# Kernel optimization log

Hardware: AMD Instinct MI355X
Metric: run time of the kernel (lower is better)

The kernel has to match this reference:

```python
"""Two consecutive layers of a hybrid diffusion / flow-matching backbone over latent tokens.

Inputs:
  x      (BATCH, SEQ, D_MODEL)      noisy latent tokens (flattened GRID_W-wide latent grid)
  c      (BATCH, D_MODEL)           per-sample conditioning vector (timestep + pooled condition)
  ctx    (BATCH, CTX_LEN, D_MODEL)  context tokens (un-noised prefix of the same trunk)
  c_ctx  (D_MODEL,)                 learned constant conditioning vector for context tokens
  plus all learned parameters (per-layer stacks).
Output:
  (BATCH, SEQ, D_MODEL) latent stream after DEPTH layers.

Layer i uses token mixer (i mod 2): 0 = chunked gMLP spatial-gating MLP, 1 = windowed
grouped-query attention with per-head sink logits and 2-D axial rotary positions. Every
layer is followed by a ConvGLU channel mixer. Sub-layers use sandwich RMSNorm with adaLN
shift/scale before the mixer and an adaLN gate on the post-norm residual branch.
"""
import jax, jax.numpy as jnp
from jax import lax

D_MODEL = 1024
BATCH = 8
SEQ = 4096
DEPTH = 2

GRID_W = 64
CTX_LEN = 256
N_MIXERS = 2
EPS = 1e-6
CHUNK = 128
A_WIDTH = 2 * D_MODEL
A_GROUPS = 8
A_GROUP_DIM = A_WIDTH // A_GROUPS
HEAD_DIM = 64
N_HEADS = D_MODEL // HEAD_DIM
N_KV_HEADS = 4
Q_PER_KV = N_HEADS // N_KV_HEADS
WINDOW = 128
BLOCK = 128
ROPE_THETA = 10000.0
N_FREQ = HEAD_DIM // 4
QKV_DIM = (N_HEADS + 2 * N_KV_HEADS) * HEAD_DIM
FFN_DIM = 2816
CONV_W = 3
N_LAYERS_A = (DEPTH + 1) // 2
N_LAYERS_B = DEPTH // 2


def rms_norm(x, g):
    xf = x.astype(jnp.float32)
    y = xf * lax.rsqrt(jnp.mean(xf * xf, axis=-1, keepdims=True) + EPS)
    return (y * g.astype(jnp.float32)).astype(x.dtype)


def layer_norm(x, g, b):
    xf = x.astype(jnp.float32)
    mu = jnp.mean(xf, axis=-1, keepdims=True)
    var = jnp.mean(jnp.square(xf - mu), axis=-1, keepdims=True)
    y = (xf - mu) * lax.rsqrt(var + EPS)
    return (y * g.astype(jnp.float32) + b.astype(jnp.float32)).astype(x.dtype)


def modulate(h, shift, scale):
    return h * (1 + scale) + shift


def chunk_mlp(h, w_in, ln_g, ln_b, w_s, b_s, w_out):
    """gMLP spatial gating within 128-position chunks (bidirectional: full W_s).
    h: (B, L, D), L a multiple of CHUNK -> (B, L, D)."""
    bsz, n_tok, _ = h.shape
    z = jax.nn.gelu(h @ w_in)
    u, v = jnp.split(z, 2, axis=-1)
    v = layer_norm(v, ln_g, ln_b)
    v = v.reshape(bsz, n_tok // CHUNK, CHUNK, A_GROUPS, A_GROUP_DIM)
    s = jnp.einsum('gpq,bnqgc->bnpgc', w_s, v) + b_s.T[None, None, :, :, None]
    return (u * s.reshape(bsz, n_tok, A_WIDTH)) @ w_out


def axial_rope_tables(n_tok):
    ROWS = n_tok // GRID_W
    row = jnp.repeat(jnp.arange(ROWS), GRID_W).astype(jnp.float32)
    col = jnp.tile(jnp.arange(GRID_W), ROWS).astype(jnp.float32)
    inv_freq = ROPE_THETA ** (-(jnp.arange(N_FREQ, dtype=jnp.float32) / N_FREQ))
    ang = jnp.concatenate([row[:, None] * inv_freq, col[:, None] * inv_freq], axis=-1)
    return jnp.cos(ang), jnp.sin(ang)


def apply_rope(x, cos, sin):
    """x: (B, L, ..., HEAD_DIM); dims i and i + HEAD_DIM/2 form a rotation pair;
    the first N_FREQ pairs rotate with the row index, the rest with the column index."""
    shape = (1, cos.shape[0]) + (1,) * (x.ndim - 3) + (cos.shape[-1],)
    c = cos.reshape(shape).astype(x.dtype)
    s = sin.reshape(shape).astype(x.dtype)
    x1, x2 = jnp.split(x, 2, axis=-1)
    return jnp.concatenate([x1 * c - x2 * s, x2 * c + x1 * s], axis=-1)


def qkv_heads(h, w_qkv, b_qkv):
    bsz, n_tok, _ = h.shape
    qkv = h @ w_qkv + b_qkv
    q, k, v = jnp.split(qkv, [N_HEADS * HEAD_DIM, (N_HEADS + N_KV_HEADS) * HEAD_DIM], axis=-1)
    q = q.reshape(bsz, n_tok, N_KV_HEADS, Q_PER_KV, HEAD_DIM)
    k = k.reshape(bsz, n_tok, N_KV_HEADS, HEAD_DIM)
    v = v.reshape(bsz, n_tok, N_KV_HEADS, HEAD_DIM)
    return q, k, v


def softmax_with_sink(logits, sink):
    """logits: (B, KVH, QPK, q, k) float32; sink: (KVH, QPK). Sink column is dropped after softmax."""
    sink_col = jnp.broadcast_to(sink.astype(jnp.float32)[None, :, :, None, None], logits.shape[:-1] + (1,))
    p = jax.nn.softmax(jnp.concatenate([logits, sink_col], axis=-1), axis=-1)
    return p[..., :-1]


def window_attention(h, hc, w_qkv, b_qkv, sink, w_o, cos, sin, with_ctx_out):
    """Latent queries: one softmax over latent keys with |q - k| <= WINDOW plus all context keys
    plus the sink. Context queries: all context keys plus the sink. Returns (y_lat, y_ctx or None)."""
    bsz, n_tok, _ = h.shape
    scale = HEAD_DIM ** -0.5
    sink = sink.reshape(N_KV_HEADS, Q_PER_KV)
    q, k, v = qkv_heads(h, w_qkv, b_qkv)
    qc, kc, vc = qkv_heads(hc, w_qkv, b_qkv)
    q = apply_rope(q, cos, sin)
    k = apply_rope(k, cos, sin)

    n_blk = n_tok // BLOCK
    band = 3 * BLOCK
    pad = ((0, 0), (BLOCK, BLOCK), (0, 0), (0, 0))
    kp = jnp.pad(k, pad)
    vp = jnp.pad(v, pad)
    qb = jnp.moveaxis(q.reshape(bsz, n_blk, BLOCK, N_KV_HEADS, Q_PER_KV, HEAD_DIM), 1, 0)
    rel = jnp.arange(BLOCK)[:, None] - jnp.arange(band)[None, :] + BLOCK
    in_window = jnp.abs(rel) <= WINDOW

    def one_block(args):
        j, qj = args
        kj = lax.dynamic_slice_in_dim(kp, j * BLOCK, band, axis=1)
        vj = lax.dynamic_slice_in_dim(vp, j * BLOCK, band, axis=1)
        kpos = j * BLOCK - BLOCK + jnp.arange(band)
        valid = in_window & ((kpos >= 0) & (kpos < n_tok))[None, :]
        s_lat = jnp.einsum('bqhgd,bkhd->bhgqk', qj, kj).astype(jnp.float32) * scale
        s_lat = jnp.where(valid, s_lat, -jnp.inf)
        s_ctx = jnp.einsum('bqhgd,bkhd->bhgqk', qj, kc).astype(jnp.float32) * scale
        p = softmax_with_sink(jnp.concatenate([s_lat, s_ctx], axis=-1), sink)
        p_lat = p[..., :band].astype(vj.dtype)
        p_ctx = p[..., band:].astype(vc.dtype)
        return (jnp.einsum('bhgqk,bkhd->bqhgd', p_lat, vj)
                + jnp.einsum('bhgqk,bkhd->bqhgd', p_ctx, vc))

    out = lax.map(one_block, (jnp.arange(n_blk), qb))
    y = jnp.moveaxis(out, 0, 1).reshape(bsz, n_tok, N_HEADS * HEAD_DIM) @ w_o

    if not with_ctx_out:
        return y, None
    s_cc = jnp.einsum('bqhgd,bkhd->bhgqk', qc, kc).astype(jnp.float32) * scale
    p_cc = softmax_with_sink(s_cc, sink).astype(vc.dtype)
    yc = jnp.einsum('bhgqk,bkhd->bqhgd', p_cc, vc).reshape(bsz, hc.shape[1], N_HEADS * HEAD_DIM) @ w_o
    return y, yc


def conv_ffn(h, w_up, conv_w, conv_b, w_down):
    """ConvGLU: centred depthwise width-3 conv over positions on the gate branch before GELU."""
    a, b = jnp.split(h @ w_up, 2, axis=-1)
    ap = jnp.pad(a, ((0, 0), (1, 1), (0, 0)))
    a = ap[:, :-2] * conv_w[0] + ap[:, 1:-1] * conv_w[1] + ap[:, 2:] * conv_w[2] + conv_b
    return (jax.nn.gelu(a) * b) @ w_down


def setup_inputs(seed: int = 0) -> dict:
    key = jax.random.key(seed)
    ks = jax.random.split(key, 24)
    n = lambda k, shape: jax.random.normal(k, shape, jnp.float32)
    D, E, F = D_MODEL, A_WIDTH, FFN_DIM
    return {
        "x": n(ks[0], (BATCH, SEQ, D)),
        "c": n(ks[1], (BATCH, D)),
        "ctx": n(ks[2], (BATCH, CTX_LEN, D)),
        "c_ctx": n(ks[3], (D,)),
        "ada_w": n(ks[4], (DEPTH, D, 6 * D)) * (0.5 * D ** -0.5),
        "ada_b": n(ks[5], (DEPTH, 6 * D)) * 0.01,
        "norm_g": 1.0 + 0.05 * n(ks[6], (DEPTH, 4, D)),
        "a_w_in": n(ks[7], (N_LAYERS_A, D, 2 * E)) * D ** -0.5,
        "a_ln_g": 1.0 + 0.05 * n(ks[8], (N_LAYERS_A, E)),
        "a_ln_b": 0.02 * n(ks[9], (N_LAYERS_A, E)),
        "a_w_s": n(ks[10], (N_LAYERS_A, A_GROUPS, CHUNK, CHUNK)) * CHUNK ** -0.5,
        "a_b_s": 1.0 + 0.05 * n(ks[11], (N_LAYERS_A, A_GROUPS, CHUNK)),
        "a_w_out": n(ks[12], (N_LAYERS_A, E, D)) * E ** -0.5,
        "b_w_qkv": n(ks[13], (N_LAYERS_B, D, QKV_DIM)) * D ** -0.5,
        "b_b_qkv": 0.02 * n(ks[14], (N_LAYERS_B, QKV_DIM)),
        "b_sink": n(ks[15], (N_LAYERS_B, N_HEADS)),
        "b_w_o": n(ks[16], (N_LAYERS_B, N_HEADS * HEAD_DIM, D)) * (N_HEADS * HEAD_DIM) ** -0.5,
        "f_w_up": n(ks[17], (DEPTH, D, 2 * F)) * D ** -0.5,
        "f_conv_w": n(ks[18], (DEPTH, CONV_W, F)) * CONV_W ** -0.5,
        "f_conv_b": 0.02 * n(ks[19], (DEPTH, F)),
        "f_w_down": n(ks[20], (DEPTH, F, D)) * F ** -0.5,
    }


def reference(x, c, ctx, c_ctx, ada_w, ada_b, norm_g, a_w_in, a_ln_g, a_ln_b, a_w_s, a_b_s,
              a_w_out, b_w_qkv, b_b_qkv, b_sink, b_w_o, f_w_up, f_conv_w, f_conv_b, f_w_down):
    n_tok = x.shape[1]
    cos, sin = axial_rope_tables(n_tok)
    silu_c = jax.nn.silu(c)
    silu_cc = jax.nn.silu(c_ctx)
    for i in range(DEPTH):
        last = i == DEPTH - 1
        mod_lat = (silu_c @ ada_w[i] + ada_b[i])[:, None, :]
        mod_ctx = (silu_cc @ ada_w[i] + ada_b[i])[None, None, :]
        sh1, sc1, g1, sh2, sc2, g2 = jnp.split(mod_lat, 6, axis=-1)
        csh1, csc1, cg1, csh2, csc2, cg2 = jnp.split(mod_ctx, 6, axis=-1)

        h = modulate(rms_norm(x, norm_g[i, 0]), sh1, sc1)
        hc = modulate(rms_norm(ctx, norm_g[i, 0]), csh1, csc1)
        j = i // N_MIXERS
        if i % N_MIXERS == 0:
            y = chunk_mlp(h, a_w_in[j], a_ln_g[j], a_ln_b[j], a_w_s[j], a_b_s[j], a_w_out[j])
            yc = None if last else chunk_mlp(hc, a_w_in[j], a_ln_g[j], a_ln_b[j], a_w_s[j], a_b_s[j], a_w_out[j])
        else:
            y, yc = window_attention(h, hc, b_w_qkv[j], b_b_qkv[j], b_sink[j], b_w_o[j], cos, sin, not last)
        x = x + g1 * rms_norm(y, norm_g[i, 1])
        if not last:
            ctx = ctx + cg1 * rms_norm(yc, norm_g[i, 1])

        h = modulate(rms_norm(x, norm_g[i, 2]), sh2, sc2)
        x = x + g2 * rms_norm(conv_ffn(h, f_w_up[i], f_conv_w[i], f_conv_b[i], f_w_down[i]), norm_g[i, 3])
        if not last:
            hc = modulate(rms_norm(ctx, norm_g[i, 2]), csh2, csc2)
            ctx = ctx + cg2 * rms_norm(conv_ffn(hc, f_w_up[i], f_conv_w[i], f_conv_b[i], f_w_down[i]), norm_g[i, 3])
    return x
```

## Files before the change

kernel.hip:

```cpp
#include <hip/hip_runtime.h>
#include <hip/hip_cooperative_groups.h>
#include <cstdio>
#include <cstdint>
namespace cg = cooperative_groups;

#ifndef MK_PER_PHASE_LAUNCH
#define MK_PER_PHASE_LAUNCH 0
#endif

#define LAS __attribute__((address_space(3)))
typedef unsigned short bf16_t;
typedef short bf16x8 __attribute__((ext_vector_type(8)));
typedef short s16x4 __attribute__((ext_vector_type(4)));
typedef float f32x4 __attribute__((ext_vector_type(4)));
typedef float f32x2 __attribute__((ext_vector_type(2)));
typedef unsigned u32x4 __attribute__((ext_vector_type(4)));
typedef unsigned u32x2 __attribute__((ext_vector_type(2)));

constexpr int D = 1024, BATCH = 8, SEQ = 4096, CTXL = 256;
constexpr int MLAT = BATCH * SEQ, MCTX = BATCH * CTXL, MALL = MLAT + MCTX;
constexpr int EW = 2048, FF = 2816, QKVD = 1536;
constexpr float EPS = 1e-6f;
constexpr float LOG2E = 1.4426950408889634f;

constexpr size_t MiB = 1u << 20;
constexpr size_t WS_MODV = 0;
constexpr size_t WS_ROPEC = 1 * MiB;
constexpr size_t WS_ROPES = WS_ROPEC + 512 * 1024;
constexpr size_t WS_BIASP = 2 * MiB;
constexpr size_t WS_WS = 2 * MiB + 64 * 1024;
constexpr size_t WS_STATS = 3 * MiB;
constexpr size_t WS_CTX = 12 * MiB;
constexpr size_t WS_WIN = 20 * MiB;
constexpr size_t WS_WOUT = 28 * MiB;
constexpr size_t WS_WQKV = 32 * MiB;
constexpr size_t WS_WO = 35 * MiB;
constexpr size_t WS_WUP = 37 * MiB;
constexpr size_t WS_WDN = 48 * MiB;
constexpr size_t WS_YH = 54 * MiB;
constexpr size_t WS_BIG = 122 * MiB;
constexpr size_t WS_OBUF = WS_BIG + 104 * MiB;
constexpr size_t WS_END = WS_BIG + (size_t)MALL * 5632 * 2;
static_assert(WS_END <= 512 * MiB, "ws map");

constexpr int LDS_BYTES = 147456;

__device__ __forceinline__ unsigned cvt_pk_bf16(float lo, float hi) { unsigned r; asm("v_cvt_pk_bf16_f32 %0, %1, %2" : "=v"(r) : "v"(lo), "v"(hi)); return r; }
__device__ __forceinline__ float bf_lo(unsigned w) { return __uint_as_float(w << 16); }
__device__ __forceinline__ float bf_hi(unsigned w) { return __uint_as_float(w & 0xffff0000u); }
__device__ __forceinline__ float wave_sum(float v) {
#pragma unroll
    for (int o = 1; o < 64; o <<= 1) v += __shfl_xor(v, o);
    return v;
}
__device__ __forceinline__ float gelu_t(float x) {
    const float u = x * (0.7978845608f + 0.0356774081f * x * x);
    const float e = __builtin_amdgcn_exp2f(-2.885390082f * u);
    return x * __builtin_amdgcn_rcpf(1.0f + e);
}
__device__ __forceinline__ int qkv_dst_row(int c) {
    if (c >= 1280) return c;
    const int head = c >> 6, d = c & 63;
    const int p = (d < 32) ? (8 * (d >> 2) + (d & 3)) : (8 * ((d - 32) >> 2) + 4 + (d & 3));
    return head * 64 + p;
}

namespace pg8 {
constexpr int BM = 256, BK = 64, HALF = 128, HTB = HALF * BK * 2, STAGE_BYTES = 8 * HTB, NXCD = 8, WGM = 8;
__host__ __device__ __forceinline__ int lds_byte(int r, int c) { const int st = (r >> 4) * 2 + (c >> 5), rr = r & 15, cc = c & 31, ob = rr * 64 + cc * 2; return st * 1024 + (ob ^ (((ob >> 9) & 1) << 5)); }
__host__ __device__ __forceinline__ void stage_rc(int b, int& R, int& C) { const int st = b / 1024, sb = b % 1024, swz = sb ^ (((sb >> 9) & 1) << 5); R = (st >> 1) * 16 + swz / 64; C = (st & 1) * 32 + (swz % 64) / 2; }
__host__ __device__ __forceinline__ int perm32(int rho) { const int n = rho >> 4, i = rho & 15; return 8 * (i >> 2) + 4 * n + (i & 3); }

struct Unit { int pm, pn; };
struct Gemm { const bf16_t* A; int lda; const bf16_t* Bt; int M, N, K; };

struct StaticOrder {
    int nM, nN, nwg, G, c;
    __host__ __device__ void init(int M, int N, int G_, int c_) { nM = M / BM; nN = N / BM; nwg = nM * nN; G = G_; c = c_; }
    __host__ __device__ bool next(int i, Unit& u) const {
        const long L = (long)i * G + c; if (L >= nwg) return false;
        int wgid = (int)L; { const int q = nwg / NXCD, r = nwg % NXCD, xcd = wgid % NXCD, off = wgid / NXCD; wgid = (xcd < r ? xcd * (q + 1) : r * (q + 1) + (xcd - r) * q) + off; }
        const int nig = WGM * nN, gid = wgid / nig, fm = gid * WGM, gsz = (nM - fm) < WGM ? (nM - fm) : WGM;
        u.pm = fm + ((wgid % nig) % gsz); u.pn = (wgid % nig) / gsz; return true;
    }
};

template <int MODE> struct Epi {
    static constexpr bool PERM = true;
    bf16_t* O; int ldc; f32x2* stats; const float* bias; const float* ropec; const float* ropes;
    __device__ __forceinline__ void operator()(const f32x4 (&acc)[2][2][4][2], const Unit& u, int wr, int wc, int fr, int fq) const {
        const int row0 = u.pm * BM + wr * 64 + fr, colt = u.pn * BM + wc * 32 + 8 * fq;
        f32x4 bv[2][2];
        if (MODE == 3) {
#pragma unroll
            for (int bj = 0; bj < 2; ++bj)
#pragma unroll
                for (int n = 0; n < 2; ++n) bv[bj][n] = *(const f32x4*)(bias + colt + bj * HALF + 4 * n);
        }
        const bool do_stats = (MODE == 2) || (MODE == 1 && u.pn >= 8);
        const int sidx = (MODE == 1 ? (u.pn - 8) : u.pn) * 4 + wc;
#pragma unroll
        for (int ai = 0; ai < 2; ++ai)
#pragma unroll
            for (int m = 0; m < 4; ++m) {
                const int row = row0 + ai * HALF + m * 16;
                bf16_t* rowp = O + (size_t)row * ldc + colt;
                float s = 0.f, q = 0.f;
                f32x4 rc, rs;
                const bool do_rope = (MODE == 3) && (u.pn < 5) && (row < MLAT);
                if (MODE == 3) {
                    if (do_rope) { const int pos = row & (SEQ - 1), mm = (wc & 1) * 4 + fq; rc = *(const f32x4*)(ropec + pos * 32 + 4 * mm); rs = *(const f32x4*)(ropes + pos * 32 + 4 * mm); }
                    else { rc = (f32x4){1.f, 1.f, 1.f, 1.f}; rs = (f32x4){0.f, 0.f, 0.f, 0.f}; }
                }
#pragma unroll
                for (int bj = 0; bj < 2; ++bj) {
                    f32x4 v0 = acc[ai][bj][m][0], v1 = acc[ai][bj][m][1];
                    if (MODE == 1) {
#pragma unroll
                        for (int j = 0; j < 4; ++j) { v0[j] = gelu_t(v0[j]); v1[j] = gelu_t(v1[j]); }
                    }
                    if (MODE == 3) {
                        v0 += bv[bj][0]; v1 += bv[bj][1];
                        const f32x4 x1 = v0, x2 = v1;
                        v0 = x1 * rc - x2 * rs; v1 = x2 * rc + x1 * rs;
                        if (u.pn < 4) { v0 *= 0.125f; v1 *= 0.125f; }
                    }
                    if (MODE == 1 || MODE == 2) {
#pragma unroll
                        for (int j = 0; j < 4; ++j) { s += v0[j] + v1[j]; q += v0[j] * v0[j] + v1[j] * v1[j]; }
                    }
                    u32x4 w; w.x = cvt_pk_bf16(v0[0], v0[1]); w.y = cvt_pk_bf16(v0[2], v0[3]); w.z = cvt_pk_bf16(v1[0], v1[1]); w.w = cvt_pk_bf16(v1[2], v1[3]);
                    *(u32x4*)(rowp + bj * HALF) = w;
                }
                if (MODE == 1 || MODE == 2) {
                    s += __shfl_xor(s, 16); s += __shfl_xor(s, 32); q += __shfl_xor(q, 16); q += __shfl_xor(q, 32);
                    if (do_stats && fq == 0) stats[(size_t)row * 32 + sidx] = (f32x2){s, q};
                }
            }
    }
};

template <class EpiT, bool ALIGN_EPI, bool SP2>
__device__ __forceinline__ void gemm_phase(LAS unsigned char* lds, const Gemm g, const StaticOrder& S, const EpiT& E) {
    const int tid = threadIdx.x, wid = __builtin_amdgcn_readfirstlane(tid >> 6), lane = tid & 63, wr = wid >> 2, wc = wid & 3, fr = lane & 15, fq = lane >> 4;
    const int K = g.K, nt = K / BK, lda = g.lda;
    unsigned voffA[2], voffB[2];
#pragma unroll
    for (int i = 0; i < 2; ++i) { int R, C; stage_rc(tid * 16 + i * 8192, R, C); const int Rb = EpiT::PERM ? ((R & ~31) + perm32(R & 31)) : R;
        voffA[i] = (unsigned)(R * lda + C) * 2u; voffB[i] = (unsigned)(Rb * K + C) * 2u; }
    const size_t kstep = (size_t)(BK * 2);
    const size_t hA = (size_t)HALF * lda * 2, hB = (size_t)HALF * K * 2;
    const size_t tA = 2 * hA, tB = 2 * hB;
    const unsigned ldsw = (unsigned)wid * 1024u;
    const int aoff = lds_byte(wr * 64 + fr, fq * 8), boff = lds_byte(wc * 32 + fr, fq * 8);
#define PG8_SA(b, h) (((b) * 2 + (h)) * HTB)
#define PG8_SB(b, h) ((4 + (b) * 2 + (h)) * HTB)
#define PG8_STAGE(bufoff, gbase, voff) do { _Pragma("unroll") for (int _i = 0; _i < 2; ++_i) \
        __builtin_amdgcn_global_load_lds((const unsigned*)((const char*)(gbase) + (voff)[_i]), (LAS unsigned*)(lds + (bufoff) + ldsw + _i * 8192), 16, 0, 0); } while (0)
#define PG8_LDA(dst, b, h) do { _Pragma("unroll") for (int m = 0; m < 4; ++m) _Pragma("unroll") for (int k = 0; k < 2; ++k) dst[m][k] = *(const LAS bf16x8*)(lds + PG8_SA(b, h) + aoff + m * 2048 + k * 1024); } while (0)
#define PG8_LDB(dst, b, h) do { _Pragma("unroll") for (int n = 0; n < 2; ++n) _Pragma("unroll") for (int k = 0; k < 2; ++k) dst[n][k] = *(const LAS bf16x8*)(lds + PG8_SB(b, h) + boff + n * 2048 + k * 1024); } while (0)
#define PG8_MMA(ai, bj, At, Bt) do { __builtin_amdgcn_s_setprio(1); _Pragma("unroll") for (int m = 0; m < 4; ++m) _Pragma("unroll") for (int n = 0; n < 2; ++n) _Pragma("unroll") for (int k = 0; k < 2; ++k) \
        acc[ai][bj][m][n] = __builtin_amdgcn_mfma_f32_16x16x32_bf16(Bt[n][k], At[m][k], acc[ai][bj][m][n], 0, 0, 0); __builtin_amdgcn_s_setprio(0); } while (0)
#define PG8_WAIT_V(n) asm volatile("s_waitcnt vmcnt(" #n ")" ::: "memory")
#define PG8_WAIT_L(n) asm volatile("s_waitcnt lgkmcnt(" #n ")" ::: "memory")
#define PG8_BAR __builtin_amdgcn_s_barrier()
#define PG8_SCHED __builtin_amdgcn_sched_barrier(0)
    Unit cur, nxt; int ui = 0;
    if (!S.next(0, cur)) return;
    f32x4 acc[2][2][4][2];
#pragma unroll
    for (int a = 0; a < 2; ++a)
#pragma unroll
        for (int b = 0; b < 2; ++b)
#pragma unroll
            for (int m = 0; m < 4; ++m)
#pragma unroll
                for (int n = 0; n < 2; ++n) acc[a][b][m][n] = (f32x4){0.f, 0.f, 0.f, 0.f};
    bf16x8 At[4][2], B0[2][2], B1[2][2];
    const char* cA = (const char*)g.A + (size_t)cur.pm * tA; const char* cB = (const char*)g.Bt + (size_t)cur.pn * tB;
    if constexpr (SP2) {
        PG8_STAGE(PG8_SB(0, 0), cB, voffB); PG8_STAGE(PG8_SB(0, 1), cB + hB, voffB); PG8_STAGE(PG8_SA(0, 0), cA, voffA); PG8_STAGE(PG8_SA(0, 1), cA + hA, voffA);
        if (wr == 1) PG8_BAR;
        PG8_WAIT_V(2); PG8_BAR;
// ... 178 lines not shown
            *(LAS u32x4*)(lds + WT_OFF + p * WSs + c16 * 16) = *(const u32x4*)(wsb + (size_t)(g * 128 + p) * 128 + c16 * 8); }
        f32x4 ga0 = *(const f32x4*)(ln_g + g * 256 + cc * 8), ga1 = *(const f32x4*)(ln_g + g * 256 + cc * 8 + 4);
        f32x4 be0 = *(const f32x4*)(ln_b + g * 256 + cc * 8), be1 = *(const f32x4*)(ln_b + g * 256 + cc * 8 + 4);
#pragma unroll 2
        for (int i = 0; i < 8; ++i) { const int q = (tid >> 5) + 16 * i; const size_t row = (size_t)chunk * 128 + q;
            f32x2 st = stats[row * 32 + (lane & 31)];
#pragma unroll
            for (int o = 1; o < 32; o <<= 1) { st.x += __shfl_xor(st.x, o); st.y += __shfl_xor(st.y, o); }
            const float mean = st.x * (1.0f / EW), var = st.y * (1.0f / EW) - mean * mean, rstd = rsqrtf(fmaxf(var, 0.f) + EPS);
            const u32x4 vw = *(const u32x4*)(Z + row * 4096 + EW + g * 256 + cc * 8);
            f32x4 v0 = (f32x4){bf_lo(vw.x), bf_hi(vw.x), bf_lo(vw.y), bf_hi(vw.y)}, v1 = (f32x4){bf_lo(vw.z), bf_hi(vw.z), bf_lo(vw.w), bf_hi(vw.w)};
            v0 = (v0 - mean) * rstd * ga0 + be0; v1 = (v1 - mean) * rstd * ga1 + be1;
            u32x4 o; o.x = cvt_pk_bf16(v0[0], v0[1]); o.y = cvt_pk_bf16(v0[2], v0[3]); o.z = cvt_pk_bf16(v1[0], v1[1]); o.w = cvt_pk_bf16(v1[2], v1[3]);
            *(LAS u32x4*)(lds + VT_OFF + q * VS + cc * 16) = o; }
        __syncthreads();
        f32x4 d[2][8];
#pragma unroll
        for (int ct = 0; ct < 2; ++ct)
#pragma unroll
            for (int pt = 0; pt < 8; ++pt) d[ct][pt] = (f32x4){0.f, 0.f, 0.f, 0.f};
        const int c0 = 32 * w;
#pragma unroll
        for (int ks = 0; ks < 4; ++ks) {
            bf16x8 af[2];
#pragma unroll
            for (int ct = 0; ct < 2; ++ct) {
                const LAS unsigned char* p0 = lds + VT_OFF + (32 * ks + 8 * g4 + qq) * VS + (c0 + 16 * ct + 4 * pp) * 2;
                const s16x4 lo = __builtin_amdgcn_ds_read_tr16_b64_v4i16((LAS s16x4*)p0);
                const s16x4 hi = __builtin_amdgcn_ds_read_tr16_b64_v4i16((LAS s16x4*)(p0 + 4 * VS));
                af[ct] = __builtin_shufflevector(lo, hi, 0, 1, 2, 3, 4, 5, 6, 7);
            }
#pragma unroll
            for (int pt = 0; pt < 8; ++pt) {
                const bf16x8 bfr = *(const LAS bf16x8*)(lds + WT_OFF + (16 * pt + l15) * WSs + (32 * ks + 8 * g4) * 2);
#pragma unroll
                for (int ct = 0; ct < 2; ++ct) d[ct][pt] = __builtin_amdgcn_mfma_f32_16x16x32_bf16(af[ct], bfr, d[ct][pt], 0, 0, 0);
            }
        }
#pragma unroll
        for (int pt = 0; pt < 8; ++pt) {
            const int p = 16 * pt + l15; const float bs = b_s[g * 128 + p];
            bf16_t* rp = Z + ((size_t)chunk * 128 + p) * 4096 + g * 256 + c0 + 4 * g4;
#pragma unroll
            for (int ct = 0; ct < 2; ++ct) {
                const u32x2 uw = *(const u32x2*)(rp + 16 * ct);
                const f32x4 s = d[ct][pt] + bs;
                u32x2 o; o.x = cvt_pk_bf16(bf_lo(uw.x) * s[0], bf_hi(uw.x) * s[1]); o.y = cvt_pk_bf16(bf_lo(uw.y) * s[2], bf_hi(uw.y) * s[3]);
                *(u32x2*)(rp + 16 * ct) = o;
            }
        }
    }
}

__device__ __forceinline__ void attn_phase(LAS unsigned char* lds, const bf16_t* QKV, bf16_t* O, const float* sink, int G, int c) {
    constexpr int KS = 144, KBUF = 64 * KS, V_OFF = 2 * KBUF, NQB = 2;
    const int tid = threadIdx.x, lane = tid & 63, w = __builtin_amdgcn_readfirstlane(tid >> 6), l15 = lane & 15, g4 = lane >> 4, qq = l15 >> 2, pp = l15 & 3;
    const int which = tid >> 8, idx = tid & 255, lkey = idx >> 2, lcp = idx & 3;
    for (int u = c; u < BATCH * 64 * 4; u += G) {
        const int b = u >> 8, jh = (u >> 2) & 63, kvh = u & 3;
        const int hq = kvh * 4 + (w >> 1), qsub = (w & 1) * 32;
        const int q0 = jh * 64;
        const size_t rowbase = (size_t)b * SEQ + q0 + qsub;
        bf16x8 qf[NQB][2];
#pragma unroll
        for (int qb = 0; qb < NQB; ++qb)
#pragma unroll
            for (int ks = 0; ks < 2; ++ks) qf[qb][ks] = *(const bf16x8*)(QKV + (rowbase + qb * 16 + l15) * QKVD + hq * 64 + ks * 32 + g4 * 8);
        const float sk = sink[hq];
        float m_[NQB], l_[NQB]; f32x4 o[4][NQB];
#pragma unroll
        for (int qb = 0; qb < NQB; ++qb) { m_[qb] = sk; l_[qb] = (g4 == 0) ? 1.0f : 0.0f;
#pragma unroll
            for (int dt = 0; dt < 4; ++dt) o[dt][qb] = (f32x4){0.f, 0.f, 0.f, 0.f}; }
        const int tt_lo = (jh < 2) ? (2 - jh) : 0, tt_hi = (65 - jh < 4) ? (65 - jh) : 4, nlat = tt_hi - tt_lo + 1, ntiles = nlat + 4;
        const int lcol = (which ? 1280 : 1024) + kvh * 64 + lcp * 16;
#define TILE_ROW(i) ((i) < nlat ? ((size_t)b * SEQ + q0 - 128 + (tt_lo + (i)) * 64 + lkey) : ((size_t)MLAT + b * CTXL + ((i) - nlat) * 64 + lkey))
        u32x4 r0, r1;
        { const bf16_t* src = QKV + TILE_ROW(0) * QKVD + lcol; r0 = *(const u32x4*)src; r1 = *(const u32x4*)(src + 8);
          LAS unsigned char* dst = lds + which * V_OFF + lkey * KS + lcp * 32; *(LAS u32x4*)dst = r0; *(LAS u32x4*)(dst + 16) = r1; }
        __syncthreads();
        for (int it = 0; it < ntiles; ++it) {
            const bool more = (it + 1 < ntiles);
            if (more) { const bf16_t* src = QKV + TILE_ROW(it + 1) * QKVD + lcol; r0 = *(const u32x4*)src; r1 = *(const u32x4*)(src + 8); }
            const LAS unsigned char* Kb = lds + (it & 1) * KBUF; const LAS unsigned char* Vb = lds + V_OFF + (it & 1) * KBUF;
            f32x4 s[4][NQB];
#pragma unroll
            for (int kt = 0; kt < 4; ++kt) {
                const bf16x8 k0 = *(const LAS bf16x8*)(Kb + (kt * 16 + l15) * KS + g4 * 16), k1 = *(const LAS bf16x8*)(Kb + (kt * 16 + l15) * KS + 64 + g4 * 16);
#pragma unroll
                for (int qb = 0; qb < NQB; ++qb) {
                    f32x4 a = __builtin_amdgcn_mfma_f32_16x16x32_bf16(k0, qf[qb][0], (f32x4){0.f, 0.f, 0.f, 0.f}, 0, 0, 0);
                    s[kt][qb] = __builtin_amdgcn_mfma_f32_16x16x32_bf16(k1, qf[qb][1], a, 0, 0, 0);
                }
            }
            bf16x8 pf[NQB][2];
#pragma unroll
            for (int qb = 0; qb < NQB; ++qb) {
                float mx = -1e30f;
                if (it < nlat) {
                    const int qi = qsub + qb * 16 + l15, tt = tt_lo + it;
#pragma unroll
                    for (int kt = 0; kt < 4; ++kt)
#pragma unroll
                        for (int r = 0; r < 4; ++r) { const int dd = qi - tt * 64 - (kt * 16 + 4 * g4 + r); const bool ok = (dd <= 0) && (dd >= -256); s[kt][qb][r] = ok ? s[kt][qb][r] : -1e30f; }
                }
#pragma unroll
                for (int kt = 0; kt < 4; ++kt)
#pragma unroll
                    for (int r = 0; r < 4; ++r) mx = fmaxf(mx, s[kt][qb][r]);
                mx = fmaxf(mx, __shfl_xor(mx, 16)); mx = fmaxf(mx, __shfl_xor(mx, 32));
                const float mnew = fmaxf(m_[qb], mx), alpha = __builtin_amdgcn_exp2f((m_[qb] - mnew) * LOG2E);
                m_[qb] = mnew;
                float ps = 0.f;
#pragma unroll
                for (int kt = 0; kt < 4; ++kt)
#pragma unroll
                    for (int r = 0; r < 4; ++r) { const float p = __builtin_amdgcn_exp2f((s[kt][qb][r] - mnew) * LOG2E); ps += p; s[kt][qb][r] = p; }
                l_[qb] = l_[qb] * alpha + ps;
#pragma unroll
                for (int dt = 0; dt < 4; ++dt) o[dt][qb] *= alpha;
#pragma unroll
                for (int kk = 0; kk < 2; ++kk) {
                    u32x4 pw; pw.x = cvt_pk_bf16(s[2 * kk][qb][0], s[2 * kk][qb][1]); pw.y = cvt_pk_bf16(s[2 * kk][qb][2], s[2 * kk][qb][3]);
                    pw.z = cvt_pk_bf16(s[2 * kk + 1][qb][0], s[2 * kk + 1][qb][1]); pw.w = cvt_pk_bf16(s[2 * kk + 1][qb][2], s[2 * kk + 1][qb][3]);
                    pf[qb][kk] = __builtin_bit_cast(bf16x8, pw);
                }
            }
#pragma unroll
            for (int kk = 0; kk < 2; ++kk)
#pragma unroll
                for (int dt = 0; dt < 4; ++dt) {
                    const LAS unsigned char* p0 = Vb + (32 * kk + 4 * g4 + qq) * KS + (16 * dt + 4 * pp) * 2;
                    const s16x4 lo = __builtin_amdgcn_ds_read_tr16_b64_v4i16((LAS s16x4*)p0);
                    const s16x4 hi = __builtin_amdgcn_ds_read_tr16_b64_v4i16((LAS s16x4*)(p0 + 16 * KS));
                    const bf16x8 vf = __builtin_shufflevector(lo, hi, 0, 1, 2, 3, 4, 5, 6, 7);
#pragma unroll
                    for (int qb = 0; qb < NQB; ++qb) o[dt][qb] = __builtin_amdgcn_mfma_f32_16x16x32_bf16(vf, pf[qb][kk], o[dt][qb], 0, 0, 0);
                }
            if (more) { LAS unsigned char* dst = lds + which * V_OFF + ((it + 1) & 1) * KBUF + lkey * KS + lcp * 32; *(LAS u32x4*)dst = r0; *(LAS u32x4*)(dst + 16) = r1; }
            __syncthreads();
        }
#undef TILE_ROW
#pragma unroll
        for (int qb = 0; qb < NQB; ++qb) {
            float l = l_[qb]; l += __shfl_xor(l, 16); l += __shfl_xor(l, 32);
            const float inv = 1.0f / l;
            bf16_t* op = O + (rowbase + qb * 16 + l15) * D + hq * 64 + 4 * g4;
#pragma unroll
            for (int dt = 0; dt < 4; ++dt) { const f32x4 v = o[dt][qb] * inv; u32x2 wv; wv.x = cvt_pk_bf16(v[0], v[1]); wv.y = cvt_pk_bf16(v[2], v[3]); *(u32x2*)(op + 16 * dt) = wv; }
        }
    }
}

constexpr int N_PHASES = 18;
__global__ void __launch_bounds__(512, 2) mega_fwd(Args args) {
    extern __shared__ __attribute__((aligned(16))) unsigned char lds_raw[];
    LAS unsigned char* lds = (LAS unsigned char*)lds_raw;
    cg::grid_group grid = cg::this_grid();
    const int tid = threadIdx.x, lane = tid & 63, wave = __builtin_amdgcn_readfirstlane(tid >> 6);
    const int G = gridDim.x, bx = blockIdx.x;
    const int gw = bx * 8 + wave, NGW = G * 8, gtid = bx * 512 + tid, NT = G * 512;
    unsigned char* ws = args.ws;
    float* modv = (float*)(ws + WS_MODV); float* ropec = (float*)(ws + WS_ROPEC); float* ropes = (float*)(ws + WS_ROPES); float* biasp = (float*)(ws + WS_BIASP);
    bf16_t* wsb = (bf16_t*)(ws + WS_WS); f32x2* stats = (f32x2*)(ws + WS_STATS); float* ctxbuf = (float*)(ws + WS_CTX);
    bf16_t* win_t = (bf16_t*)(ws + WS_WIN); bf16_t* wout_t = (bf16_t*)(ws + WS_WOUT); bf16_t* wqkv_t = (bf16_t*)(ws + WS_WQKV); bf16_t* wo_t = (bf16_t*)(ws + WS_WO);
    bf16_t* wup_t = (bf16_t*)(ws + WS_WUP); bf16_t* wdn_t = (bf16_t*)(ws + WS_WDN);
    bf16_t* YH = (bf16_t*)(ws + WS_YH); bf16_t* BIG = (bf16_t*)(ws + WS_BIG); bf16_t* OBUF = (bf16_t*)(ws + WS_OBUF);
    const float* norm_g = args.in[I_NORMG];
    const int lo = args.ph_lo, hi = args.ph_hi;
#ifndef PHMASK
#define PHMASK 0x3ffff
#endif
#define IN(k) (((PHMASK >> (k)) & 1) && lo <= (k) && (k) < hi)
#define SEAM(k) do { if (IN(k) && IN((k) + 1)) { __syncthreads(); grid.sync(); } } while (0)

    if (IN(0)) {
        LAS float* sil = (LAS float*)(lds + 8 * 8448);
        for (int i = tid; i < 9 * 1024; i += 512) { const float v = (i < 8192) ? args.in[I_C][i] : args.in[I_CCTX][i - 8192]; sil[i] = v / (1.0f + __expf(-v)); }
        __syncthreads();
        LAS float* scr = (LAS float*)(lds + wave * 8448);
        constexpr int I_MOD = 192, I_WIN = 16 * 128, I_WOUT = 32 * 32, I_WQKV = 16 * 48, I_WO = 16 * 32, I_WUP = 16 * 176, I_WDN = 44 * 32;
        constexpr int NITEMS = I_MOD + I_WIN + I_WOUT + I_WQKV + I_WO + I_WUP + I_WDN;
        for (int it = gw; it < NITEMS; it += NGW) {
            int r = it;
            if (r < I_MOD) {
                const int layer = r / 96, col = (r % 96) * 64 + lane;
                const float* W = args.in[I_ADAW] + (size_t)layer * 1024 * 6144 + col;
                float acc[9];
#pragma unroll
                for (int b = 0; b < 9; ++b) acc[b] = 0.f;
                for (int k = 0; k < 1024; k += 4) {
                    const float w0 = W[(size_t)k * 6144], w1 = W[(size_t)(k + 1) * 6144], w2 = W[(size_t)(k + 2) * 6144], w3 = W[(size_t)(k + 3) * 6144];
#pragma unroll
                    for (int b = 0; b < 9; ++b) { const f32x4 sv = *(const LAS f32x4*)(sil + b * 1024 + k); acc[b] += sv[0] * w0 + sv[1] * w1 + sv[2] * w2 + sv[3] * w3; }
                }
                const float ab = args.in[I_ADAB][layer * 6144 + col];
#pragma unroll
                for (int b = 0; b < 9; ++b) modv[(size_t)(layer * 9 + b) * 6144 + col] = acc[b] + ab;
                continue;
            }
            r -= I_MOD;
            if (r < I_WIN) { transpose_item(args.in[I_AWIN], 1024, 4096, win_t, false, scr, r, lane); continue; } r -= I_WIN;
            if (r < I_WOUT) { transpose_item(args.in[I_AWOUT], 2048, 1024, wout_t, false, scr, r, lane); continue; } r -= I_WOUT;
            if (r < I_WQKV) { transpose_item(args.in[I_BWQKV], 1024, 1536, wqkv_t, true, scr, r, lane); continue; } r -= I_WQKV;
            if (r < I_WO) { transpose_item(args.in[I_BWO], 1024, 1024, wo_t, false, scr, r, lane); continue; } r -= I_WO;
            if (r < I_WUP) { transpose_item(args.in[I_FWUP], 1024, 5632, wup_t, false, scr, r, lane); continue; } r -= I_WUP;
            transpose_item(args.in[I_FWDN], 2816, 1024, wdn_t, false, scr, r, lane);
        }
        for (int i = gtid; i < 8 * 128 * 128 / 2; i += NT) { const f32x2 v = *(const f32x2*)(args.in[I_AWS] + 2 * i); ((unsigned*)wsb)[i] = cvt_pk_bf16(v.x, v.y); }
        for (int i = gtid; i < SEQ * 32; i += NT) {
            const int pos = i >> 5, f = i & 31; const float p = (f < 16) ? (float)(pos >> 6) : (float)(pos & 63);
            const float inv_freq = exp2f(-(float)(f & 15) * (13.287712379549449f / 16.0f));
            const float ang = p * inv_freq;
            double rev = (double)ang * 0.15915494309189535; rev -= floor(rev);
            ropec[i] = __builtin_amdgcn_cosf((float)rev); ropes[i] = __builtin_amdgcn_sinf((float)rev);
        }
        for (int i = gtid; i < QKVD; i += NT) biasp[qkv_dst_row(i)] = args.in[I_BBQKV][i];
    }
    SEAM(0);

    if (IN(1)) {
        RowArgs A{}; A.xin_lat = args.in[I_X]; A.xin_ctx = args.in[I_CTX]; A.Y = nullptr;
        A.ng_pre = norm_g + 0 * D; A.hmod = modv; A.sh_off = 0; A.sc_off = D; A.H = YH; A.nrows = MALL;
        row_phase(A, gw, NGW, lane);
    }
    SEAM(1);

    if (IN(2)) {
        pg8::Gemm g{YH, D, win_t, MALL, 4096, D}; pg8::StaticOrder S; S.init(MALL, 4096, G, bx);
        pg8::Epi<1> E{BIG, 4096, stats, nullptr, nullptr, nullptr};
        pg8::gemm_phase<pg8::Epi<1>, true, true>(lds, g, S, E);
    }
    SEAM(2);

    if (IN(3)) sgate_phase(lds, BIG, stats, wsb, args.in[I_ABS], args.in[I_ALNG], args.in[I_ALNB], G, bx);
    SEAM(3);

    if (IN(4)) {
        pg8::Gemm g{BIG, 4096, wout_t, MALL, D, EW}; pg8::StaticOrder S; S.init(MALL, D, G, bx);
        pg8::Epi<2> E{YH, D, stats, nullptr, nullptr, nullptr};
        pg8::gemm_phase<pg8::Epi<2>, true, true>(lds, g, S, E);
    }
    SEAM(4);

#define LAYER_TAIL(LI, PH, NROWS, XIN_LAT, XIN_CTX)                                                                               \
    if (IN(PH)) {                                                                                                                \
        RowArgs A{}; A.xin_lat = (XIN_LAT); A.xin_ctx = (XIN_CTX); A.xout_lat = args.out; A.xout_ctx = ctxbuf;                   \
        A.Y = YH; A.stats = stats; A.gmod = modv + (LI) * 9 * 6144; A.gate_off = 2 * D; A.ng_post = norm_g + ((LI) * 4 + 1) * D; \
        A.ng_pre = norm_g + ((LI) * 4 + 2) * D; A.hmod = modv + (LI) * 9 * 6144; A.sh_off = 3 * D; A.sc_off = 4 * D; A.H = YH; A.nrows = (NROWS); \
        row_phase(A, gw, NGW, lane);                                                                                             \
    }                                                                                                                            \
    SEAM(PH);                                                                                                                    \
    if (IN((PH) + 1)) {                                                                                                          \
        pg8::Gemm g{YH, D, wup_t, (NROWS), 2 * FF, D}; pg8::StaticOrder S; S.init((NROWS), 2 * FF, G, bx);                       \
        pg8::Epi<0> E{BIG, 2 * FF, nullptr, nullptr, nullptr, nullptr};                                                          \
        pg8::gemm_phase<pg8::Epi<0>, true, true>(lds, g, S, E);                                                                  \
    }                                                                                                                            \
    SEAM((PH) + 1);                                                                                                              \
    if (IN((PH) + 2)) conv_phase(BIG, args.in[I_FCONVW] + (LI) * 3 * FF, args.in[I_FCONVB] + (LI) * FF, (NROWS), gtid, NT);      \
    SEAM((PH) + 2);                                                                                                              \
    if (IN((PH) + 3)) {                                                                                                          \
        pg8::Gemm g{BIG + FF, 2 * FF, wdn_t, (NROWS), D, FF}; pg8::StaticOrder S; S.init((NROWS), D, G, bx);                     \
        pg8::Epi<2> E{YH, D, stats, nullptr, nullptr, nullptr};                                                                  \
        pg8::gemm_phase<pg8::Epi<2>, true, true>(lds, g, S, E);                                                                  \
    }                                                                                                                            \
    SEAM((PH) + 3);

    LAYER_TAIL(0, 5, MALL, args.in[I_X], args.in[I_CTX])

    if (IN(9)) {
        RowArgs A{}; A.xin_lat = args.out; A.xin_ctx = ctxbuf; A.xout_lat = args.out; A.xout_ctx = ctxbuf;
        A.Y = YH; A.stats = stats; A.gmod = modv; A.gate_off = 5 * D; A.ng_post = norm_g + 3 * D;
        A.ng_pre = norm_g + 4 * D; A.hmod = modv + 9 * 6144; A.sh_off = 0; A.sc_off = D; A.H = YH; A.nrows = MALL;
        row_phase(A, gw, NGW, lane);
        LAS float* scr = (LAS float*)(lds + wave * 8448);
        constexpr int I_WUP = 16 * 176, I_WDN = 44 * 32;
        for (int it = gw; it < I_WUP + I_WDN; it += NGW) {
            if (it < I_WUP) transpose_item(args.in[I_FWUP] + (size_t)D * 2 * FF, 1024, 5632, wup_t, false, scr, it, lane);
            else transpose_item(args.in[I_FWDN] + (size_t)FF * D, 2816, 1024, wdn_t, false, scr, it - I_WUP, lane);
        }
    }
    SEAM(9);

    if (IN(10)) {
        pg8::Gemm g{YH, D, wqkv_t, MALL, QKVD, D}; pg8::StaticOrder S; S.init(MALL, QKVD, G, bx);
        pg8::Epi<3> E{BIG, QKVD, nullptr, biasp, ropec, ropes};
        pg8::gemm_phase<pg8::Epi<3>, true, true>(lds, g, S, E);
    }
    SEAM(10);

    if (IN(11)) attn_phase(lds, BIG, OBUF, args.in[I_BSINK], G, bx);
    SEAM(11);

    if (IN(12)) {
        pg8::Gemm g{OBUF, D, wo_t, MLAT, D, D}; pg8::StaticOrder S; S.init(MLAT, D, G, bx);
        pg8::Epi<2> E{YH, D, stats, nullptr, nullptr, nullptr};
        pg8::gemm_phase<pg8::Epi<2>, true, true>(lds, g, S, E);
    }
    SEAM(12);

    LAYER_TAIL(1, 13, MLAT, args.out, ctxbuf)

    if (IN(17)) {
        RowArgs A{}; A.xin_lat = args.out; A.xin_ctx = ctxbuf; A.xout_lat = args.out; A.xout_ctx = ctxbuf;
        A.Y = YH; A.stats = stats; A.gmod = modv + 9 * 6144; A.gate_off = 5 * D; A.ng_post = norm_g + 7 * D;
        A.H = nullptr; A.nrows = MLAT;
        row_phase(A, gw, NGW, lane);
    }
#undef IN
#undef SEAM
}

extern "C" void kernel_launch(void* const* d_in, const int* in_sizes, int n_in, void* d_out, int out_size, void* d_ws, size_t ws_size, hipStream_t stream) {
    static int grid = 0;
    if (grid == 0) {
        if (n_in != 21 || ws_size < WS_END) { fprintf(stderr, "kernel_launch: expected 21 inputs and >= %zu bytes of workspace (got %d, %zu)\n", (size_t)WS_END, n_in, ws_size); grid = -1; return; }
        int dev = 0, cus = 0, per_cu = 0;
        hipGetDevice(&dev); hipDeviceGetAttribute(&cus, hipDeviceAttributeMultiprocessorCount, dev);
        if (hipFuncSetAttribute((const void*)mega_fwd, hipFuncAttributeMaxDynamicSharedMemorySize, LDS_BYTES) != hipSuccess) { fprintf(stderr, "kernel_launch: hipFuncSetAttribute failed\n"); grid = -1; return; }
        if (hipOccupancyMaxActiveBlocksPerMultiprocessor(&per_cu, (const void*)mega_fwd, 512, LDS_BYTES) != hipSuccess || per_cu < 1) { fprintf(stderr, "kernel_launch: occupancy query says %d\n", per_cu); per_cu = 1; }
        (void)hipGetLastError();
        grid = cus * 1;
    }
    if (grid < 0) return;
    Args a{};
    for (int i = 0; i < 21; ++i) a.in[i] = (const float*)d_in[i];
    a.out = (float*)d_out; a.ws = (unsigned char*)d_ws;
#if MK_PER_PHASE_LAUNCH
    for (int p = 0; p < N_PHASES; ++p) { a.ph_lo = p; a.ph_hi = p + 1; hipLaunchKernelGGL(mega_fwd, dim3(grid), dim3(512), LDS_BYTES, stream, a); }
#else
    a.ph_lo = 0; a.ph_hi = N_PHASES;
    void* kargs[] = {&a};
    hipError_t e = hipLaunchCooperativeKernel((const void*)mega_fwd, dim3(grid), dim3(512), kargs, LDS_BYTES, stream);
    if (e != hipSuccess) fprintf(stderr, "cooperative launch failed: %s (grid %d)\n", hipGetErrorString(e), grid);
#endif
}
```

Baseline: 3.226 ms.

## Replace cooperative grid.sync with hierarchical per-XCD atomic barrier between phases

Adds a two-level software grid barrier in which blocks first arrive on a per-XCD counter and one leader per XCD then arrives on a top-level counter, with generation counters and a spin timeout. It replaces grid.sync at every phase seam except the first, aiming to cut cross-die atomic traffic and barrier latency. It also adds a PROBE_DBL macro that can repeat phases for timing, which is off by default, and a memset of the barrier region before each launch. The risks are the extra memset launch, timeout-based escape that could silently break synchronisation, and memory-ordering subtleties.

Result: faster. 2.911 ms (-9.7%).

```diff
diff --git a/kernel.hip b/kernel.hip
--- a/kernel.hip
+++ b/kernel.hip
@@ -29,6 +29,7 @@
 constexpr size_t WS_ROPES = WS_ROPEC + 512 * 1024;
 constexpr size_t WS_BIASP = 2 * MiB;
 constexpr size_t WS_WS = 2 * MiB + 64 * 1024;
+constexpr size_t WS_BAR = 2 * MiB + 512 * 1024;
 constexpr size_t WS_STATS = 3 * MiB;
 constexpr size_t WS_CTX = 12 * MiB;
 constexpr size_t WS_WIN = 20 * MiB;
@@ -513,6 +514,75 @@
     }
 }
 
+#define XB_TMO      128
+#define XB_XCNT(j)  (256  + 64 * (j))
+#define XB_XSUB(j)  (1280 + 64 * (j))
+#define XB_XGEN(j)  (2304 + 64 * (j))
+#define XB_TOP      3328
+#define XB_TOPGEN   3392
+#define XCD_BAR_WORDS 3456
+#define XB_SPIN_CAP (1u << 18)
+
+__device__ __forceinline__ unsigned xb_ld(unsigned* p)              { return __hip_atomic_load(p, __ATOMIC_RELAXED, __HIP_MEMORY_SCOPE_AGENT); }
+__device__ __forceinline__ unsigned xb_add(unsigned* p, unsigned v) { return __hip_atomic_fetch_add(p, v, __ATOMIC_RELAXED, __HIP_MEMORY_SCOPE_AGENT); }
+__device__ __forceinline__ unsigned xb_xcc_id() { return (unsigned)__builtin_amdgcn_s_getreg((3 << 11) | 20) & 0xFu; }
+#define XB_SPIN(cond, bar) do { unsigned _sp = 0; while (cond) { __builtin_amdgcn_s_sleep(1); \
+    if ((++_sp & 255u) == 0u) { if (xb_ld(&(bar)[XB_TMO])) break; if (_sp > XB_SPIN_CAP) { atomicAdd(&(bar)[XB_TMO], 1u); break; } } } } while (0)
+
+struct XcdBarrier {
+    unsigned* bar; unsigned x;
+    volatile LAS unsigned* st;
+};
+
+__device__ __forceinline__ XcdBarrier xcd_barrier_post(unsigned* bar, volatile LAS unsigned* st) {
+    XcdBarrier b; b.bar = bar; b.x = xb_xcc_id(); b.st = st;
+    if (threadIdx.x == 0) (void)xb_add(&bar[XB_XCNT(b.x)], 1u);
+    return b;
+}
+__device__ __forceinline__ void xcd_barrier_complete(unsigned* bar, unsigned x, unsigned& nloc, unsigned& nx) {
+    const unsigned G = gridDim.x * gridDim.y * gridDim.z;
+    unsigned sum, cnt, mine, sp = 0u;
+    for (;;) {
+        sum = 0u; cnt = 0u; mine = 0u;
+#pragma unroll
+        for (unsigned j = 0; j < 16; ++j) { const unsigned c = xb_ld(&bar[XB_XCNT(j)]); sum += c; cnt += (c > 0u) ? 1u : 0u; mine = (j == x) ? c : mine; }
+        if (sum == G) break;
+        __builtin_amdgcn_s_sleep(1);
+        if ((++sp & 255u) == 0u) { if (xb_ld(&bar[XB_TMO])) break; if (sp > XB_SPIN_CAP) { atomicAdd(&bar[XB_TMO], 1u); break; } }
+    }
+    nloc = mine > 0u ? mine : 1u; nx = cnt > 0u ? cnt : 1u;
+}
+
+__device__ __forceinline__ void xcd_barrier(const XcdBarrier& b) {
+    asm volatile("s_waitcnt vmcnt(0)" ::: "memory");
+    __syncthreads();
+    if (threadIdx.x == 0) {
+        unsigned* bar = b.bar;
+        __builtin_amdgcn_s_waitcnt(0);
+        unsigned nloc = b.st[0], nx = b.st[1];
+        if (nloc == 0u) { xcd_barrier_complete(bar, b.x, nloc, nx); b.st[0] = nloc; b.st[1] = nx; }
+        const unsigned old = xb_add(&bar[XB_XSUB(b.x)], 1u);
+        const unsigned gen = old / nloc;
+        if (old + 1u == (gen + 1u) * nloc) {
+            __builtin_amdgcn_fence(__ATOMIC_RELEASE, "agent");
+            asm volatile("s_waitcnt vmcnt(0)" ::: "memory");
+            const unsigned og = xb_add(&bar[XB_TOP], 1u);
+            const unsigned tg = og / nx;
+            if (og + 1u == (tg + 1u) * nx) xb_add(&bar[XB_TOPGEN], 1u);
+            else XB_SPIN(xb_ld(&bar[XB_TOPGEN]) == tg, bar);
+            __builtin_amdgcn_fence(__ATOMIC_ACQUIRE, "agent");
+            xb_add(&bar[XB_XGEN(b.x)], 1u);
+            asm volatile("s_waitcnt vmcnt(0)" ::: "memory");
+        } else {
+            XB_SPIN(xb_ld(&bar[XB_XGEN(b.x)]) == gen, bar);
+            __builtin_amdgcn_fence(__ATOMIC_ACQUIRE, "agent");
+            asm volatile("s_waitcnt vmcnt(0)" ::: "memory");
+        }
+    }
+    __syncthreads();
+}
+
+
 constexpr int N_PHASES = 18;
 __global__ void __launch_bounds__(512, 2) mega_fwd(Args args) {
     extern __shared__ __attribute__((aligned(16))) unsigned char lds_raw[];
@@ -528,14 +598,23 @@
     bf16_t* wup_t = (bf16_t*)(ws + WS_WUP); bf16_t* wdn_t = (bf16_t*)(ws + WS_WDN);
     bf16_t* YH = (bf16_t*)(ws + WS_YH); bf16_t* BIG = (bf16_t*)(ws + WS_BIG); bf16_t* OBUF = (bf16_t*)(ws + WS_OBUF);
     const float* norm_g = args.in[I_NORMG];
+    volatile LAS unsigned* xst = (volatile LAS unsigned*)(lds + LDS_BYTES - 64);
+    if (tid < 2) xst[tid] = 0u;
+    __syncthreads();
+    XcdBarrier xbar = xcd_barrier_post((unsigned*)(ws + WS_BAR), xst);
     const int lo = args.ph_lo, hi = args.ph_hi;
 #ifndef PHMASK
 #define PHMASK 0x3ffff
 #endif
 #define IN(k) (((PHMASK >> (k)) & 1) && lo <= (k) && (k) < hi)
-#define SEAM(k) do { if (IN(k) && IN((k) + 1)) { __syncthreads(); grid.sync(); } } while (0)
-
-    if (IN(0)) {
+#ifndef PROBE_DBL
+#define PROBE_DBL 0
+#endif
+#define REP(k) for (int rep_ = 0; rep_ < 1 + ((PROBE_DBL >> (k)) & 1); ++rep_)
+#define SEAM(k) do { if (IN(k) && IN((k) + 1)) { if ((k) == 0) { __syncthreads(); grid.sync(); } else xcd_barrier(xbar); } } while (0)
+
+    if (IN(0)) REP(0) {
+        __syncthreads();
         LAS float* sil = (LAS float*)(lds + 8 * 8448);
         for (int i = tid; i < 9 * 1024; i += 512) { const float v = (i < 8192) ? args.in[I_C][i] : args.in[I_CCTX][i - 8192]; sil[i] = v / (1.0f + __expf(-v)); }
         __syncthreads();
@@ -580,14 +659,14 @@
     }
     SEAM(0);
 
-    if (IN(1)) {
+    if (IN(1)) REP(1) {
         RowArgs A{}; A.xin_lat = args.in[I_X]; A.xin_ctx = args.in[I_CTX]; A.Y = nullptr;
         A.ng_pre = norm_g + 0 * D; A.hmod = modv; A.sh_off = 0; A.sc_off = D; A.H = YH; A.nrows = MALL;
         row_phase(A, gw, NGW, lane);
     }
     SEAM(1);
 
-    if (IN(2)) {
+    if (IN(2)) REP(2) {
         pg8::Gemm g{YH, D, win_t, MALL, 4096, D}; pg8::StaticOrder S; S.init(MALL, 4096, G, bx);
         pg8::Epi<1> E{BIG, 4096, stats, nullptr, nullptr, nullptr};
         pg8::gemm_phase<pg8::Epi<1>, true, true>(lds, g, S, E);
@@ -597,7 +676,7 @@
     if (IN(3)) sgate_phase(lds, BIG, stats, wsb, args.in[I_ABS], args.in[I_ALNG], args.in[I_ALNB], G, bx);
     SEAM(3);
 
-    if (IN(4)) {
+    if (IN(4)) REP(4) {
         pg8::Gemm g{BIG, 4096, wout_t, MALL, D, EW}; pg8::StaticOrder S; S.init(MALL, D, G, bx);
         pg8::Epi<2> E{YH, D, stats, nullptr, nullptr, nullptr};
         pg8::gemm_phase<pg8::Epi<2>, true, true>(lds, g, S, E);
@@ -612,7 +691,7 @@
         row_phase(A, gw, NGW, lane);                                                                                             \
     }                                                                                                                            \
     SEAM(PH);                                                                                                                    \
-    if (IN((PH) + 1)) {                                                                                                          \
+    if (IN((PH) + 1)) REP((PH) + 1) {                                                                                                     \
         pg8::Gemm g{YH, D, wup_t, (NROWS), 2 * FF, D}; pg8::StaticOrder S; S.init((NROWS), 2 * FF, G, bx);                       \
         pg8::Epi<0> E{BIG, 2 * FF, nullptr, nullptr, nullptr, nullptr};                                                          \
         pg8::gemm_phase<pg8::Epi<0>, true, true>(lds, g, S, E);                                                                  \
@@ -620,7 +699,7 @@
     SEAM((PH) + 1);                                                                                                              \
     if (IN((PH) + 2)) conv_phase(BIG, args.in[I_FCONVW] + (LI) * 3 * FF, args.in[I_FCONVB] + (LI) * FF, (NROWS), gtid, NT);      \
     SEAM((PH) + 2);                                                                                                              \
-    if (IN((PH) + 3)) {                                                                                                          \
+    if (IN((PH) + 3)) REP((PH) + 3) {                                                                                                     \
         pg8::Gemm g{BIG + FF, 2 * FF, wdn_t, (NROWS), D, FF}; pg8::StaticOrder S; S.init((NROWS), D, G, bx);                     \
         pg8::Epi<2> E{YH, D, stats, nullptr, nullptr, nullptr};                                                                  \
         pg8::gemm_phase<pg8::Epi<2>, true, true>(lds, g, S, E);                                                                  \
@@ -643,17 +722,17 @@
     }
     SEAM(9);
 
-    if (IN(10)) {
+    if (IN(10)) REP(10) {
         pg8::Gemm g{YH, D, wqkv_t, MALL, QKVD, D}; pg8::StaticOrder S; S.init(MALL, QKVD, G, bx);
         pg8::Epi<3> E{BIG, QKVD, nullptr, biasp, ropec, ropes};
         pg8::gemm_phase<pg8::Epi<3>, true, true>(lds, g, S, E);
     }
     SEAM(10);
 
-    if (IN(11)) attn_phase(lds, BIG, OBUF, args.in[I_BSINK], G, bx);
+    if (IN(11)) REP(11) attn_phase(lds, BIG, OBUF, args.in[I_BSINK], G, bx);
     SEAM(11);
 
-    if (IN(12)) {
+    if (IN(12)) REP(12) {
         pg8::Gemm g{OBUF, D, wo_t, MLAT, D, D}; pg8::StaticOrder S; S.init(MLAT, D, G, bx);
         pg8::Epi<2> E{YH, D, stats, nullptr, nullptr, nullptr};
         pg8::gemm_phase<pg8::Epi<2>, true, true>(lds, g, S, E);
@@ -687,6 +766,7 @@
     Args a{};
     for (int i = 0; i < 21; ++i) a.in[i] = (const float*)d_in[i];
     a.out = (float*)d_out; a.ws = (unsigned char*)d_ws;
+    (void)hipMemsetAsync((unsigned char*)d_ws + WS_BAR, 0, 16384, stream);
 #if MK_PER_PHASE_LAUNCH
     for (int p = 0; p < N_PHASES; ++p) { a.ph_lo = p; a.ph_hi = p + 1; hipLaunchKernelGGL(mega_fwd, dim3(grid), dim3(512), LDS_BYTES, stream, a); }
 #else
```
